# Kernel tuning notes

Hardware: AMD Instinct MI355X
Metric: run time of the kernel (lower is better)

Reference implementation:

```python
import jax, jax.numpy as jnp
from jax import lax

D_MODEL = 1024
BATCH = 2
SEQ = 8192
DEPTH = 2

GRID_W = 64
CTX_LEN = 256
N_EVEN = (DEPTH + 1) // 2
N_ODD = DEPTH // 2
N_MOD = 6
EPS = 1e-6
NEG = -1e30
D_LRU = D_MODEL // 2
LRU_HEADS = 8
LRU_HEAD_DIM = D_LRU // LRU_HEADS
LRU_C = 8.0
CONV_A_W = 4
D_SC = D_MODEL // 2
CONV_B_W = 3
RC_IN_WIDTH = 2 * D_LRU + 3 * D_SC
HEAD_DIM = 64
N_Q_HEADS = D_MODEL // HEAD_DIM
N_KV_HEADS = 4
GQA_GROUP = N_Q_HEADS // N_KV_HEADS
D_Q = N_Q_HEADS * HEAD_DIM
D_KV = N_KV_HEADS * HEAD_DIM
WINDOW = 128
BLOCK = 128
ROPE_BASE = 10000.0
ROPE_FREQS = HEAD_DIM // 4
D_FF = -(-8 * D_MODEL // (3 * 256)) * 256


def rmsnorm(x, g):
    x32 = x.astype(jnp.float32)
    y = x32 * lax.rsqrt(jnp.mean(x32 * x32, axis=-1, keepdims=True) + EPS)
    return (y * g.astype(jnp.float32)).astype(x.dtype)


def modulate(h, shift, scale):
    return h * (1 + scale) + shift


def swiglu(h, w_in, w_out):
    g, u = jnp.split(h @ w_in, 2, axis=-1)
    return (jax.nn.silu(g) * u) @ w_out


def depthwise_conv(x, w, pad):
    return lax.conv_general_dilated(
        x, w[:, None, :], window_strides=(1,), padding=[pad],
        dimension_numbers=('NWC', 'WIO', 'NWC'), feature_group_count=x.shape[-1])


def block_diag(x, w, b):
    B_, T, _ = x.shape
    xh = x.reshape(B_, T, LRU_HEADS, LRU_HEAD_DIM)
    return (jnp.einsum('bthi,hij->bthj', xh, w) + b).reshape(B_, T, D_LRU)


def rglru_coeffs(xc, r_w, r_b, i_w, i_b, lam):
    r = jax.nn.sigmoid(block_diag(xc, r_w, r_b).astype(jnp.float32))
    ig = jax.nn.sigmoid(block_diag(xc, i_w, i_b).astype(jnp.float32))
    log_a = -LRU_C * r * jax.nn.softplus(-lam.astype(jnp.float32))
    a = jnp.exp(log_a)
    mult = jnp.sqrt(jnp.maximum(-jnp.expm1(2.0 * log_a), 1e-12))
    return a, mult * ig * xc.astype(jnp.float32)


def _lin_combine(left, right):
    a_l, b_l = left
    a_r, b_r = right
    return a_r * a_l, a_r * b_l + b_r


def linear_scan(a, b, h0):
    a_cum, b_cum = lax.associative_scan(_lin_combine, (a, b), axis=1)
    h = a_cum * h0[:, None, :] + b_cum
    return h, h[:, -1]


def bidir_rglru(xc_c, xc_l, r_w, r_b, i_w, i_b, lam):
    outs_c, outs_l = [], []
    for d in range(2):
        ac, bc = rglru_coeffs(xc_c, r_w[d], r_b[d], i_w[d], i_b[d], lam[d])
        al, bl = rglru_coeffs(xc_l, r_w[d], r_b[d], i_w[d], i_b[d], lam[d])
        if d == 1:
            ac, bc, al, bl = (jnp.flip(t, axis=1) for t in (ac, bc, al, bl))
        hc, hc_last = linear_scan(ac, bc, jnp.zeros_like(ac[:, 0]))
        hl, _ = linear_scan(al, bl, hc_last)
        if d == 1:
            hc, hl = jnp.flip(hc, axis=1), jnp.flip(hl, axis=1)
        outs_c.append(hc)
        outs_l.append(hl)
    return outs_c[0] + outs_c[1], outs_l[0] + outs_l[1]


def rc_mixer(hc, hl, w_in, conv_a_w, conv_a_b, r_w, r_b, i_w, i_b, lam, conv_b_w, w_out, ctx_out):
    splits = [D_LRU, 2 * D_LRU, 2 * D_LRU + D_SC, 2 * D_LRU + 2 * D_SC]
    xa_c, ga_c, bg_c, cg_c, v_c = jnp.split(hc @ w_in, splits, axis=-1)
    xa_l, ga_l, bg_l, cg_l, v_l = jnp.split(hl @ w_in, splits, axis=-1)
    xa_c = depthwise_conv(xa_c, conv_a_w, (2, 1)) + conv_a_b
    xa_l = depthwise_conv(xa_l, conv_a_w, (2, 1)) + conv_a_b
    hsum_c, hsum_l = bidir_rglru(xa_c, xa_l, r_w, r_b, i_w, i_b, lam)

    def merge(hsum, ga, bg, cg, v):
        ya = hsum.astype(ga.dtype) * jax.nn.gelu(ga)
        yb = bg * depthwise_conv(cg * v, conv_b_w, (1, 1))
        return jnp.concatenate([ya, yb], axis=-1) @ w_out

    yl = merge(hsum_l, ga_l, bg_l, cg_l, v_l)
    yc = merge(hsum_c, ga_c, bg_c, cg_c, v_c) if ctx_out else None
    return yc, yl


def rope_2d(x, cos, sin):
    S = x.shape[1]
    bshape = (1, S) + (1,) * (x.ndim - 3) + (2, ROPE_FREQS)
    c, s = cos.reshape(bshape), sin.reshape(bshape)
    xr = x.reshape(x.shape[:-1] + (2, 2, ROPE_FREQS))
    x1, x2 = xr[..., 0, :], xr[..., 1, :]
    out = jnp.stack([x1 * c - x2 * s, x2 * c + x1 * s], axis=-2)
    return out.reshape(x.shape)


def attn_mixer(hc, hl, w_qkv, sink, w_out, cos, sin, ctx_out):
    B_, S, _ = hl.shape
    T = hc.shape[1]
    nb = S // BLOCK
    scale = HEAD_DIM ** -0.5

    def qkv(h):
        L = h.shape[1]
        q, k, v = jnp.split(h @ w_qkv, [D_Q, D_Q + D_KV], axis=-1)
        return (q.reshape(B_, L, N_KV_HEADS, GQA_GROUP, HEAD_DIM),
                k.reshape(B_, L, N_KV_HEADS, HEAD_DIM),
                v.reshape(B_, L, N_KV_HEADS, HEAD_DIM))

    ql, kl, vl = qkv(hl)
    qc, kc, vc = qkv(hc)
    ql, kl = rope_2d(ql, cos, sin), rope_2d(kl, cos, sin)
    sink32 = sink.astype(jnp.float32).reshape(N_KV_HEADS, GQA_GROUP, 1, 1)

    qb = ql.reshape(B_, nb, BLOCK, N_KV_HEADS, GQA_GROUP, HEAD_DIM) * scale

    def band(t):
        tb = t.reshape(B_, nb, BLOCK, N_KV_HEADS, HEAD_DIM)
        tp = jnp.pad(tb, ((0, 0), (1, 1), (0, 0), (0, 0), (0, 0)))
        return jnp.concatenate([tp[:, :-2], tp[:, 1:-1], tp[:, 2:]], axis=2)

    kw, vw = band(kl), band(vl)
    qi = jnp.arange(BLOCK)[:, None]
    kj = jnp.arange(3 * BLOCK)[None, :]
    in_window = jnp.abs(kj - BLOCK - qi) <= WINDOW
    kblk = jnp.arange(nb)[:, None] + (jnp.arange(3 * BLOCK) // BLOCK)[None, :] - 1
    valid = (kblk >= 0) & (kblk < nb)
    mask = in_window[None] & valid[:, None, :]

    s_win = jnp.einsum('bnqhgd,bnkhd->bnhgqk', qb, kw).astype(jnp.float32)
    s_win = jnp.where(mask[None, :, None, None], s_win, NEG)
    s_ctx = jnp.einsum('bnqhgd,bchd->bnhgqc', qb, kc).astype(jnp.float32)
    m = jnp.maximum(jnp.maximum(s_win.max(-1, keepdims=True), s_ctx.max(-1, keepdims=True)), sink32)
    e_win = jnp.exp(s_win - m)
    e_ctx = jnp.exp(s_ctx - m)
    denom = e_win.sum(-1, keepdims=True) + e_ctx.sum(-1, keepdims=True) + jnp.exp(sink32 - m)
    o = (jnp.einsum('bnhgqk,bnkhd->bnhgqd', e_win.astype(vl.dtype), vw)
         + jnp.einsum('bnhgqc,bchd->bnhgqd', e_ctx.astype(vl.dtype), vc))
    o = (o / denom.astype(o.dtype)).transpose(0, 1, 4, 2, 3, 5).reshape(B_, S, D_Q)
    yl = o @ w_out

    yc = None
    if ctx_out:
        sc = jnp.einsum('bihgd,bjhd->bhgij', qc * scale, kc).astype(jnp.float32)
        mc = jnp.maximum(sc.max(-1, keepdims=True), sink32)
        ec = jnp.exp(sc - mc)
        dc = ec.sum(-1, keepdims=True) + jnp.exp(sink32 - mc)
        oc = jnp.einsum('bhgij,bjhd->bhgid', ec.astype(vc.dtype), vc) / dc.astype(vc.dtype)
        yc = oc.transpose(0, 3, 1, 2, 4).reshape(B_, T, D_Q) @ w_out
    return yc, yl


def setup_inputs(seed: int = 0) -> dict:
    key = jax.random.key(seed)
    ks = iter(jax.random.split(key, 40))
    D = D_MODEL

    def nrm(shape, scale):
        return jax.random.normal(next(ks), shape, jnp.float32) * scale

    a_c = jax.random.uniform(next(ks), (N_EVEN, 2, D_LRU), jnp.float32, minval=0.9, maxval=0.999)
    sig = a_c ** (1.0 / LRU_C)
    rc_lambda = jnp.log(sig) - jnp.log1p(-sig)
    return {
        "x": nrm((BATCH, SEQ, D), 1.0),
        "c": nrm((BATCH, D), 1.0),
        "ctx": nrm((BATCH, CTX_LEN, D), 1.0),
        "c_ctx": nrm((D,), 1.0),
        "ada_w": nrm((DEPTH, D, N_MOD * D), 0.5 * D ** -0.5),
        "ada_b": nrm((DEPTH, N_MOD * D), 0.02),
        "norm_mix_g": 1.0 + nrm((DEPTH, D), 0.05),
        "norm_ffn_g": 1.0 + nrm((DEPTH, D), 0.05),
        "norm_final_g": 1.0 + nrm((D,), 0.05),
        "ffn_w_in": nrm((DEPTH, D, 2 * D_FF), D ** -0.5),
        "ffn_w_out": nrm((DEPTH, D_FF, D), D_FF ** -0.5),
        "rc_w_in": nrm((N_EVEN, D, RC_IN_WIDTH), D ** -0.5),
        "rc_conv_a_w": nrm((N_EVEN, CONV_A_W, D_LRU), CONV_A_W ** -0.5),
        "rc_conv_a_b": nrm((N_EVEN, D_LRU), 0.02),
        "rc_gate_r_w": nrm((N_EVEN, 2, LRU_HEADS, LRU_HEAD_DIM, LRU_HEAD_DIM), LRU_HEAD_DIM ** -0.5),
        "rc_gate_r_b": nrm((N_EVEN, 2, LRU_HEADS, LRU_HEAD_DIM), 0.02),
        "rc_gate_i_w": nrm((N_EVEN, 2, LRU_HEADS, LRU_HEAD_DIM, LRU_HEAD_DIM), LRU_HEAD_DIM ** -0.5),
        "rc_gate_i_b": nrm((N_EVEN, 2, LRU_HEADS, LRU_HEAD_DIM), 0.02),
        "rc_lambda": rc_lambda,
        "rc_conv_b_w": nrm((N_EVEN, CONV_B_W, D_SC), CONV_B_W ** -0.5),
        "rc_w_out": nrm((N_EVEN, D_LRU + D_SC, D), (D_LRU + D_SC) ** -0.5),
        "at_w_qkv": nrm((N_ODD, D, D_Q + 2 * D_KV), D ** -0.5),
        "at_sink": nrm((N_ODD, N_Q_HEADS), 0.5),
        "at_w_out": nrm((N_ODD, D_Q, D), D_Q ** -0.5),
    }


def reference(x, c, ctx, c_ctx, ada_w, ada_b, norm_mix_g, norm_ffn_g, norm_final_g,
              ffn_w_in, ffn_w_out, rc_w_in, rc_conv_a_w, rc_conv_a_b, rc_gate_r_w, rc_gate_r_b,
              rc_gate_i_w, rc_gate_i_b, rc_lambda, rc_conv_b_w, rc_w_out,
              at_w_qkv, at_sink, at_w_out):
    S = x.shape[1]
    ROWS = S // GRID_W
    row = jnp.repeat(jnp.arange(ROWS), GRID_W).astype(jnp.float32)
    col = jnp.tile(jnp.arange(GRID_W), ROWS).astype(jnp.float32)
    inv_freq = ROPE_BASE ** (-jnp.arange(ROPE_FREQS, dtype=jnp.float32) / ROPE_FREQS)
    ang = jnp.stack([row[:, None] * inv_freq, col[:, None] * inv_freq], axis=1)
    cos, sin = jnp.cos(ang).astype(x.dtype), jnp.sin(ang).astype(x.dtype)

    silu_c = jax.nn.silu(c)
    silu_cc = jax.nn.silu(c_ctx)
    xl, xc = x, ctx
    for i in range(DEPTH):
        last = i == DEPTH - 1
        j = i // 2
        mod_l = jnp.split((silu_c @ ada_w[i] + ada_b[i])[:, None, :], N_MOD, axis=-1)
        mod_c = jnp.split(silu_cc @ ada_w[i] + ada_b[i], N_MOD, axis=-1)
        sh1_l, sc1_l, g1_l, sh2_l, sc2_l, g2_l = mod_l
        sh1_c, sc1_c, g1_c, sh2_c, sc2_c, g2_c = mod_c

        hl = modulate(rmsnorm(xl, norm_mix_g[i]), sh1_l, sc1_l)
        hc = modulate(rmsnorm(xc, norm_mix_g[i]), sh1_c, sc1_c)
        if i % 2 == 0:
            yc, yl = rc_mixer(hc, hl, rc_w_in[j], rc_conv_a_w[j], rc_conv_a_b[j],
                              rc_gate_r_w[j], rc_gate_r_b[j], rc_gate_i_w[j], rc_gate_i_b[j],
                              rc_lambda[j], rc_conv_b_w[j], rc_w_out[j], not last)
        else:
            yc, yl = attn_mixer(hc, hl, at_w_qkv[j], at_sink[j], at_w_out[j], cos, sin, not last)

        xl = xl + g1_l * yl
        hl = modulate(rmsnorm(xl, norm_ffn_g[i]), sh2_l, sc2_l)
        xl = xl + g2_l * swiglu(hl, ffn_w_in[i], ffn_w_out[i])
        if not last:
            xc = xc + g1_c * yc
            hc = modulate(rmsnorm(xc, norm_ffn_g[i]), sh2_c, sc2_c)
            xc = xc + g2_c * swiglu(hc, ffn_w_in[i], ffn_w_out[i])
    return rmsnorm(xl, norm_final_g)
```

## Files before the change

### kernel.hip

```cpp
#include <hip/hip_runtime.h>
#include <hip/hip_cooperative_groups.h>
#include <cstdio>
#include <cstdint>
namespace cg = cooperative_groups;
namespace pg8 {
#define PG8_LAS __attribute__((address_space(3)))
typedef unsigned short bf16_t;
typedef short bf16x8 __attribute__((ext_vector_type(8)));
typedef float f32x4 __attribute__((ext_vector_type(4)));
typedef unsigned u32x4 __attribute__((ext_vector_type(4)));
constexpr int BM = 256, BK = 64, HALF = 128, HTB = HALF * BK * 2  , STAGE_BYTES = 8 * HTB, NXCD = 8, WGM = 8;

__host__ __device__ __forceinline__ int lds_byte(int r, int c) { const int st = (r >> 4) * 2 + (c >> 5), rr = r & 15, cc = c & 31, ob = rr * 64 + cc * 2; return st * 1024 + (ob ^ (((ob >> 9) & 1) << 5)); }
__host__ __device__ __forceinline__ void stage_rc(int b, int& R, int& C) { const int st = b / 1024, sb = b % 1024, swz = sb ^ (((sb >> 9) & 1) << 5); R = (st >> 1) * 16 + swz / 64; C = (st & 1) * 32 + (swz % 64) / 2; }
__host__ __device__ __forceinline__ int perm32(int rho) { const int n = rho >> 4, i = rho & 15; return 8 * (i >> 2) + 4 * n + (i & 3); }

struct Unit { int pm, pn, ord; };
struct Gemm { const bf16_t* A; const bf16_t* Bt; int M, N, K; };

struct StaticOrder {
    int nM, nN, nwg, G, c;
    __host__ __device__ void init(int M, int N, int G_, int c_) { nM = M / BM; nN = N / BM; nwg = nM * nN; G = G_; c = c_; }
    __host__ __device__ bool next(int i, Unit& u) const {
        const long L = (long)i * G + c; if (L >= nwg) return false;
        int wgid = (int)L; { const int q = nwg / NXCD, r = nwg % NXCD, xcd = wgid % NXCD, off = wgid / NXCD; wgid = (xcd < r ? xcd * (q + 1) : r * (q + 1) + (xcd - r) * q) + off; }
        const int nig = WGM * nN, gid = wgid / nig, fm = gid * WGM, gsz = (nM - fm) < WGM ? (nM - fm) : WGM;
        u.pm = fm + ((wgid % nig) % gsz); u.pn = (wgid % nig) / gsz; return true;
    }
    __device__ __forceinline__ void a_ready(const Unit&) const {}
    __device__ __forceinline__ void done(const Unit&) const {}
};
template <class Epi, class Sched, bool ALIGN_EPI = false, bool SP2 = false>
__device__ __forceinline__ void gemm_phase(PG8_LAS unsigned char* lds, const Gemm g, const Sched& S, const Epi& E) {
    const int tid = threadIdx.x, wid = __builtin_amdgcn_readfirstlane(tid >> 6), lane = tid & 63, wr = wid >> 2, wc = wid & 3, fr = lane & 15, fq = lane >> 4;
    const int K = g.K, nt = K / BK;
    unsigned voffA[2], voffB[2];
#pragma unroll
    for (int i = 0; i < 2; ++i) { int R, C; stage_rc(tid * 16 + i * 8192, R, C); const int Rb = Epi::PERM ? ((R & ~31) + perm32(R & 31)) : R;
        voffA[i] = (unsigned)(R * K + C) * 2u; voffB[i] = (unsigned)(Rb * K + C) * 2u; }
    const size_t kstep = (size_t)(BK * 2);
    const size_t hstep = (size_t)HALF * K * 2;
    const size_t tstep = 2 * hstep;
    const unsigned ldsw = (unsigned)wid * 1024u;
    const int aoff = lds_byte(wr * 64 + fr, fq * 8), boff = lds_byte(wc * 32 + fr, fq * 8);
#define PG8_SA(b, h) (((b) * 2 + (h)) * HTB)
#define PG8_SB(b, h) ((4 + (b) * 2 + (h)) * HTB)
#define PG8_STAGE(bufoff, gbase, voff) do { _Pragma("unroll") for (int _i = 0; _i < 2; ++_i) \
        __builtin_amdgcn_global_load_lds((const unsigned*)((const char*)(gbase) + (voff)[_i]), (PG8_LAS unsigned*)(lds + (bufoff) + ldsw + _i * 8192), 16, 0, 0); } while (0)
#define PG8_LDA(dst, b, h) do { _Pragma("unroll") for (int m = 0; m < 4; ++m) _Pragma("unroll") for (int k = 0; k < 2; ++k) dst[m][k] = *(const PG8_LAS bf16x8*)(lds + PG8_SA(b, h) + aoff + m * 2048 + k * 1024); } while (0)
#define PG8_LDB(dst, b, h) do { _Pragma("unroll") for (int n = 0; n < 2; ++n) _Pragma("unroll") for (int k = 0; k < 2; ++k) dst[n][k] = *(const PG8_LAS bf16x8*)(lds + PG8_SB(b, h) + boff + n * 2048 + k * 1024); } while (0)
#define PG8_MMA(ai, bj, At, Bt) do { __builtin_amdgcn_s_setprio(1); _Pragma("unroll") for (int m = 0; m < 4; ++m) _Pragma("unroll") for (int n = 0; n < 2; ++n) _Pragma("unroll") for (int k = 0; k < 2; ++k) \
        acc[ai][bj][m][n] = __builtin_amdgcn_mfma_f32_16x16x32_bf16(Bt[n][k], At[m][k], acc[ai][bj][m][n], 0, 0, 0); __builtin_amdgcn_s_setprio(0); } while (0)
#define PG8_WAIT_V(n) asm volatile("s_waitcnt vmcnt(" #n ")" ::: "memory")
#define PG8_WAIT_L(n) asm volatile("s_waitcnt lgkmcnt(" #n ")" ::: "memory")
#define PG8_BAR __builtin_amdgcn_s_barrier()
#define PG8_SCHED __builtin_amdgcn_sched_barrier(0)
    Unit cur, nxt; int ui = 0;
    if (!S.next(0, cur)) return; cur.ord = 0;
// ... 103 lines not shown

constexpr int DM = 1024, NB = 2, SEQ = 8192, CTX = 256;
constexpr int ML = NB * SEQ, MC = NB * CTX, MT = ML + MC;
constexpr int DFF = 2816, RCW = 2560, NQKV = 1536, DLRU = 512;
constexpr int NCH = 264;
constexpr int NWAVES = 8;
constexpr float LOG2E = 1.4426950408889634f;
constexpr float QSCALE = 0.125f * LOG2E;

constexpr size_t MiB = 1u << 20;
constexpr size_t WS_WRCIN = 0, WS_WRCOUT = 5 * MiB, WS_WFIN0 = 7 * MiB, WS_WFIN1 = 18 * MiB, WS_WFOUT0 = 29 * MiB, WS_WFOUT1 = 29 * MiB + 5632 * 1024,
                 WS_WQKV = 40 * MiB, WS_WAOUT = 43 * MiB;
constexpr size_t WS_SMALL = 45 * MiB;
constexpr size_t WS_GW = WS_SMALL, WS_MOD = WS_SMALL + 256 * 1024, WS_ROPEC = WS_SMALL + 512 * 1024, WS_ROPES = WS_ROPEC + 8192, WS_SP8 = WS_ROPES + 8192,
                 WS_SUMA = WS_SMALL + 1 * MiB, WS_SUMB = WS_SMALL + 3 * MiB + 256 * 1024, WS_HIN = WS_SMALL + 5 * MiB + 512 * 1024;
constexpr size_t WS_HB = 53 * MiB;
constexpr size_t WS_X = 86 * MiB;
constexpr size_t WS_R1 = 152 * MiB;
constexpr size_t WS_Q = WS_R1, WS_KV = WS_R1 + 33 * MiB, WS_O = WS_KV + 17 * MiB;
constexpr size_t WS_SSP = 244 * MiB;
constexpr size_t WS_BV = 246 * MiB, WS_GM = 247 * MiB;
constexpr size_t WS_BTAIL = 235 * MiB;
constexpr size_t WS_CTL = 243 * MiB, CTL_BYTES = 65536;
constexpr size_t WS_END = 248 * MiB;
static_assert(WS_O + (size_t)ML * DM * 2 <= WS_CTL && WS_R1 + (size_t)MT * DFF * 2 <= WS_CTL, "ws map");
static_assert(WS_SUMB - WS_SUMA >= (size_t)NB * NCH * 2 * DLRU * 4 && WS_HIN + (size_t)NB * NCH * 2 * DLRU * 4 <= WS_HB, "ws small map");

constexpr int LDS_BYTES = 147456;

struct Args { const float* in[24]; float* out; unsigned char* ws; int ph_lo, ph_hi; };

DI unsigned pk2(float lo, float hi) { f32x2_t v = {lo, hi}; bf16x2_t b = __builtin_convertvector(v, bf16x2_t); return __builtin_bit_cast(unsigned, b); }
DI float bflo(unsigned u) { return __uint_as_float(u << 16); }
DI float bfhi(unsigned u) { return __uint_as_float(u & 0xffff0000u); }
DI f32x4 unpack4(u32x2 u) { return (f32x4){bflo(u.x), bfhi(u.x), bflo(u.y), bfhi(u.y)}; }
DI u32x2 pack4(f32x4 v) { u32x2 r; r.x = pk2(v[0], v[1]); r.y = pk2(v[2], v[3]); return r; }
DI float wave_sum(float v) {
#pragma unroll
    for (int o = 1; o < 64; o <<= 1) v += __shfl_xor(v, o);
    return v;
}
DI float fast_exp(float x) { return __builtin_amdgcn_exp2f(x * LOG2E); }
DI float sigmoidf_(float x) { return __builtin_amdgcn_rcpf(1.f + fast_exp(-x)); }
DI float siluf_(float x) { return x * sigmoidf_(x); }
DI float gelu_tanh(float x) { const float u = 0.7978845608028654f * (x + 0.044715f * x * x * x); return x * __builtin_amdgcn_rcpf(1.f + fast_exp(-2.f * u)); }
DI int bsel(int row) { return row < SEQ ? 0 : (row < ML ? 1 : 2); }

// ... 443 lines not shown
    for (int k = 0; k < 3; ++k) { w[k][0] = *(const f32x4*)(convB + k * DLRU + 8 * lane); w[k][1] = *(const f32x4*)(convB + k * DLRU + 8 * lane + 4); }
    for (int tile = gw; tile < MT / 8; tile += NGW) {
        const int row0 = tile * 8;
        const int seq0 = row0 < ML ? (row0 & ~(SEQ - 1)) : ML + ((row0 - ML) & ~(CTX - 1)), seqlen = row0 < ML ? SEQ : CTX;
        const bf16* up = U + (size_t)row0 * RCW + 8 * lane;
        u32x4 cgr[10], vr[10], bgr[8];
#pragma unroll
        for (int i = 0; i < 10; ++i) { const int r = row0 - 1 + i; const bool ok = (r >= seq0) && (r < seq0 + seqlen); const bf16* q = up + (ptrdiff_t)(ok ? i - 1 : 0) * RCW;
            cgr[i] = *(const u32x4*)(q + 3 * DLRU); vr[i] = *(const u32x4*)(q + 4 * DLRU); if (!ok) { cgr[i] = (u32x4){0u, 0u, 0u, 0u}; } }
#pragma unroll
        for (int i = 0; i < 8; ++i) bgr[i] = *(const u32x4*)(up + (size_t)i * RCW + 2 * DLRU);
        f32x4 p[10][2];
#pragma unroll
        for (int i = 0; i < 10; ++i) { p[i][0] = unpack4((u32x2){cgr[i].x, cgr[i].y}) * unpack4((u32x2){vr[i].x, vr[i].y}); p[i][1] = unpack4((u32x2){cgr[i].z, cgr[i].w}) * unpack4((u32x2){vr[i].z, vr[i].w}); }
#pragma unroll
        for (int i = 0; i < 8; ++i) {
            const f32x4 o0 = unpack4((u32x2){bgr[i].x, bgr[i].y}) * (w[0][0] * p[i][0] + w[1][0] * p[i + 1][0] + w[2][0] * p[i + 2][0]);
            const f32x4 o1 = unpack4((u32x2){bgr[i].z, bgr[i].w}) * (w[0][1] * p[i][1] + w[1][1] * p[i + 1][1] + w[2][1] * p[i + 2][1]);
            const u32x2 q0 = pack4(o0), q1 = pack4(o1);
            *(u32x4*)(Y + (size_t)(row0 + i) * DM + DLRU + 8 * lane) = (u32x4){q0.x, q0.y, q1.x, q1.y}; }
    }
}

DI void attn_phase(const Args& a, LAS unsigned char* lds, int tid, int lane, int wave) {
    unsigned char* ws = a.ws;
    const bf16* Q = (const bf16*)(ws + WS_Q); const bf16* KV = (const bf16*)(ws + WS_KV);
    bf16* O = (bf16*)(ws + WS_O);
    const float* sink = a.in[22];
    const int r32 = lane & 31, hi = lane >> 5, srow = tid >> 3, sch = tid & 7;
    constexpr int TB = 64 * 144;
    for (int u = blockIdx.x; u < NB * 128 * 4; u += gridDim.x) {
        const int hk = u & 3, q64 = (u >> 2) & 127, b = u >> 9;
        const int head = hk * 4 + (wave >> 1);
        const int qrow = q64 * 64 + (wave & 1) * 32 + r32;
        bf16x8 qr[4];
#pragma unroll
        for (int d0 = 0; d0 < 4; ++d0) qr[d0] = *(const bf16x8*)(Q + (size_t)(b * SEQ + qrow) * DM + head * 64 + 16 * d0 + 8 * hi);
        const int kt_lo = q64 - 2 < 0 ? 0 : q64 - 2, kt_hi = q64 + 2 > 127 ? 127 : q64 + 2, nwin = kt_hi - kt_lo + 1, nt = nwin + 4;
        float m = sink[head] * LOG2E, l = (hi == 0) ? 1.f : 0.f;
        f32x16 o[2];
#pragma unroll
        for (int i = 0; i < 16; ++i) { o[0][i] = 0.f; o[1][i] = 0.f; }
        u32x4 kreg, vreg;
#define ATT_LOAD(t) do { const int rowk_ = ((t) < nwin) ? (b * SEQ + (kt_lo + (t)) * 64 + srow) : (ML + b * CTX + ((t) - nwin) * 64 + srow); \
            const bf16* kp_ = KV + (size_t)rowk_ * 512 + hk * 64 + sch * 8; kreg = *(const u32x4*)kp_; vreg = *(const u32x4*)(kp_ + 256); } while (0)
#define ATT_STORE(buf) do { *(LAS u32x4*)(lds + (buf) * 2 * TB + srow * 144 + sch * 16) = kreg; \
            LAS bf16* vt_ = (LAS bf16*)(lds + (buf) * 2 * TB + TB + (sch * 8) * 144 + srow * 2); \
            vt_[0 * 72] = (bf16)(vreg.x & 0xffffu); vt_[1 * 72] = (bf16)(vreg.x >> 16); vt_[2 * 72] = (bf16)(vreg.y & 0xffffu); vt_[3 * 72] = (bf16)(vreg.y >> 16); \
            vt_[4 * 72] = (bf16)(vreg.z & 0xffffu); vt_[5 * 72] = (bf16)(vreg.z >> 16); vt_[6 * 72] = (bf16)(vreg.w & 0xffffu); vt_[7 * 72] = (bf16)(vreg.w >> 16); } while (0)
        ATT_LOAD(0); ATT_STORE(0);
        __syncthreads();
        for (int t = 0; t < nt; ++t) {
            const int buf = t & 1;
            if (t + 1 < nt) ATT_LOAD(t + 1);
            const LAS unsigned char* kb_ = lds + buf * 2 * TB; const LAS unsigned char* vb_ = kb_ + TB;
            f32x16 p[2];
#pragma unroll
            for (int i = 0; i < 16; ++i) { p[0][i] = 0.f; p[1][i] = 0.f; }
#pragma unroll
            for (int sub = 0; sub < 2; ++sub)
#pragma unroll
                for (int d0 = 0; d0 < 4; ++d0) { const bf16x8 kf = *(const LAS bf16x8*)(kb_ + (32 * sub + r32) * 144 + (16 * d0 + 8 * hi) * 2);
                    p[sub] = __builtin_amdgcn_mfma_f32_32x32x16_bf16(kf, qr[d0], p[sub], 0, 0, 0); }
            if (t < nwin) { const int kt = kt_lo + t;
                if (kt == q64 - 2 || kt == q64 + 2) {
#pragma unroll
                    for (int sub = 0; sub < 2; ++sub)
#pragma unroll
                        for (int r = 0; r < 16; ++r) { const int kpos = kt * 64 + 32 * sub + (r & 3) + 8 * (r >> 2) + 4 * hi; const int df = kpos - qrow;
                            if (df > 128 || df < -128) p[sub][r] = -1e30f; }
                } }
            float mx = p[0][0];
#pragma unroll
            for (int r = 1; r < 16; ++r) mx = fmaxf(mx, p[0][r]);
#pragma unroll
            for (int r = 0; r < 16; ++r) mx = fmaxf(mx, p[1][r]);
            mx = fmaxf(mx, __shfl_xor(mx, 32));
            const float mnew = fmaxf(m, mx), sc = __builtin_amdgcn_exp2f(m - mnew); m = mnew;
            float ls = 0.f;
#pragma unroll
            for (int sub = 0; sub < 2; ++sub)
#pragma unroll
                for (int r = 0; r < 16; ++r) { const float e = __builtin_amdgcn_exp2f(p[sub][r] - m); p[sub][r] = e; ls += e; }
            l = l * sc + ls;
#pragma unroll
            for (int i = 0; i < 16; ++i) { o[0][i] *= sc; o[1][i] *= sc; }
            bf16x8 pb[4];
#pragma unroll
            for (int ks = 0; ks < 4; ++ks) { const int sub = ks >> 1, r0 = 8 * (ks & 1);
                u32x4 w; w.x = pk2(p[sub][r0], p[sub][r0 + 1]); w.y = pk2(p[sub][r0 + 2], p[sub][r0 + 3]); w.z = pk2(p[sub][r0 + 4], p[sub][r0 + 5]); w.w = pk2(p[sub][r0 + 6], p[sub][r0 + 7]);
                pb[ks] = __builtin_bit_cast(bf16x8, w); }
#pragma unroll
            for (int dt = 0; dt < 2; ++dt)
#pragma unroll
                for (int ks = 0; ks < 4; ++ks) { const LAS unsigned char* vp = vb_ + (32 * dt + r32) * 144 + (16 * ks + 4 * hi) * 2;
                    const u32x2 lo = *(const LAS u32x2*)vp, hi2 = *(const LAS u32x2*)(vp + 16);
                    u32x4 w; w.x = lo.x; w.y = lo.y; w.z = hi2.x; w.w = hi2.y;
                    o[dt] = __builtin_amdgcn_mfma_f32_32x32x16_bf16(__builtin_bit_cast(bf16x8, w), pb[ks], o[dt], 0, 0, 0); }
            if (t + 1 < nt) ATT_STORE(buf ^ 1);
            __syncthreads();
        }
#undef ATT_LOAD
#undef ATT_STORE
        const float lt = l + __shfl_xor(l, 32), inv = 1.0f / lt;
        bf16* op = O + (size_t)(b * SEQ + qrow) * DM + head * 64;
#pragma unroll
        for (int dt = 0; dt < 2; ++dt)
#pragma unroll
            for (int rq = 0; rq < 4; ++rq) { f32x4 v = {o[dt][4 * rq] * inv, o[dt][4 * rq + 1] * inv, o[dt][4 * rq + 2] * inv, o[dt][4 * rq + 3] * inv};
                *(u32x2*)(op + 32 * dt + 8 * rq + 4 * hi) = pack4(v); }
    }
}

#define XB_TMO      128
#define XB_XCNT(j)  (256  + 64 * (j))
#define XB_XSUB(j)  (1280 + 64 * (j))
#define XB_XGEN(j)  (2304 + 64 * (j))
#define XB_TOP      3328
#define XB_TOPGEN   3392
#define XCD_BAR_WORDS 3456
#define XB_SPIN_CAP (1u << 18)

__device__ __forceinline__ unsigned xb_ld(unsigned* p)              { return __hip_atomic_load(p, __ATOMIC_RELAXED, __HIP_MEMORY_SCOPE_AGENT); }
__device__ __forceinline__ unsigned xb_add(unsigned* p, unsigned v) { return __hip_atomic_fetch_add(p, v, __ATOMIC_RELAXED, __HIP_MEMORY_SCOPE_AGENT); }
__device__ __forceinline__ unsigned xb_xcc_id() { return (unsigned)__builtin_amdgcn_s_getreg((3 << 11) | 20) & 0xFu; }
#define XB_SPIN(cond, bar) do { unsigned _sp = 0; while (cond) { __builtin_amdgcn_s_sleep(1); \
    if ((++_sp & 255u) == 0u) { if (xb_ld(&(bar)[XB_TMO])) break; if (_sp > XB_SPIN_CAP) { atomicAdd(&(bar)[XB_TMO], 1u); break; } } } } while (0)

struct XcdBarrier {
    unsigned* bar; unsigned x;
    volatile LAS unsigned* st;
};

// ... 25 lines not shown
        unsigned nloc = b.st[0], nx = b.st[1];
        if (nloc == 0u) { xcd_barrier_complete(bar, b.x, nloc, nx); b.st[0] = nloc; b.st[1] = nx; }
        const unsigned old = xb_add(&bar[XB_XSUB(b.x)], 1u);
        const unsigned gen = old / nloc;
        if (old + 1u == (gen + 1u) * nloc) {
            __builtin_amdgcn_fence(__ATOMIC_RELEASE, "agent");
            asm volatile("s_waitcnt vmcnt(0)" ::: "memory");
            const unsigned og = xb_add(&bar[XB_TOP], 1u);
            const unsigned tg = og / nx;
            if (og + 1u == (tg + 1u) * nx) xb_add(&bar[XB_TOPGEN], 1u);
            else XB_SPIN(xb_ld(&bar[XB_TOPGEN]) == tg, bar);
            __builtin_amdgcn_fence(__ATOMIC_ACQUIRE, "agent");
            xb_add(&bar[XB_XGEN(b.x)], 1u);
            asm volatile("s_waitcnt vmcnt(0)" ::: "memory");
        } else {
            XB_SPIN(xb_ld(&bar[XB_XGEN(b.x)]) == gen, bar);
            __builtin_amdgcn_fence(__ATOMIC_ACQUIRE, "agent");
            asm volatile("s_waitcnt vmcnt(0)" ::: "memory");
        }
    }
    __syncthreads();
}

constexpr int N_PHASES = 18;
__global__ void __launch_bounds__(NWAVES * 64, 2) fwd_kernel(Args a) {
    extern __shared__ __attribute__((aligned(16))) unsigned char lds_raw[];
    LAS unsigned char* lds = (LAS unsigned char*)lds_raw;
    cg::grid_group grid = cg::this_grid();
    const int tid = threadIdx.x, lane = tid & 63, wave = __builtin_amdgcn_readfirstlane(tid >> 6);
    unsigned char* ws = a.ws;
    const int lo = a.ph_lo, hi = a.ph_hi, G = gridDim.x, bx = blockIdx.x;
#ifndef PHASE_MASK
#define PHASE_MASK 0x3ffff
#endif
#define IN(k) (((PHASE_MASK >> (k)) & 1) && lo <= (k) && (k) < hi)
    {
        if (tid < 64) ((LAS unsigned*)(lds + 131072))[tid] = 0u;
        __syncthreads();
    }
    XcdBarrier bar = xcd_barrier_post((unsigned*)(ws + WS_CTL), (volatile LAS unsigned*)(lds + 131072 + 64));
    if (a.ph_lo < 0) grid.sync();
#define GSYNC() xcd_barrier(bar)
#define SEAM(k) do { if (IN(k) && (k) + 1 < hi) GSYNC(); } while (0)
#ifndef RPT_MASK
#define RPT_MASK 0
#endif
#ifndef RPT_N
#define RPT_N 1
#endif
#ifndef EXTRA_SYNCS
#define EXTRA_SYNCS 0
#endif
#define PHASE(k, ...) do { if (IN(k)) { __VA_ARGS__; if ((RPT_MASK >> (k)) & 1) { for (int rp_ = 0; rp_ < RPT_N; ++rp_) { GSYNC(); __VA_ARGS__; } } } SEAM(k); } while (0)
    bf16* HB = (bf16*)(ws + WS_HB); float* X = (float*)(ws + WS_X);
    bf16* U = (bf16*)(ws + WS_R1); bf16* FH = (bf16*)(ws + WS_R1);
    const float* MOD = (const float*)(ws + WS_MOD); const float* GM = (const float*)(ws + WS_GM); const float* BV = (const float*)(ws + WS_BV); float* SSP = (float*)(ws + WS_SSP);
    const float* xin = a.in[0]; const float* ctxin = a.in[2];

    PHASE(0, prologue(a, lds, tid, lane, wave););
    PHASE(1, norm_mod_phase(xin, ctxin, MT, a.in[6], MOD, 0, 1, HB, wave, lane); aux_phase(a, tid, wave, lane););
    PHASE(2, pg8::Gemm g{HB, (const bf16*)(ws + WS_WRCIN), MT, RCW, DM}; pg8::StaticOrder S; S.init(MT, RCW, G, bx);
        EpiStore E{U, RCW}; pg8::gemm_phase<EpiStore, pg8::StaticOrder, true, true>(lds, g, S, E););
    PHASE(3, rg1_phase(a, lds, tid, lane, wave););
    PHASE(4, rg_carry_phase(a, lds, wave, lane); sc_phase(a, wave, lane););
    PHASE(5, rg3_phase(a, wave, lane););
    PHASE(6, pg8::Gemm g{HB, (const bf16*)(ws + WS_WRCOUT), MT, DM, DM}; pg8::StaticOrder S; S.init(MT, DM, G, bx);
        EpiResid E{xin, ctxin, X, MOD + 2 * 1024, (bf16*)a.out, GM, SSP}; pg8::gemm_phase<EpiResid, pg8::StaticOrder, true, true>(lds, g, S, E););
    PHASE(8, pg8::Gemm g{(const bf16*)a.out, (const bf16*)(ws + WS_WFIN0), MT, 2 * DFF, DM}; pg8::StaticOrder S; S.init(MT, 2 * DFF, G, bx);
        rstd_table(lds, SSP, S, tid); EpiSwiGLU E{FH, DFF, lds, BV}; pg8::gemm_phase<EpiSwiGLU, pg8::StaticOrder, true, true>(lds, g, S, E););
    PHASE(9, pg8::Gemm g{FH, (const bf16*)(ws + WS_WFOUT0), MT, DM, DFF}; pg8::StaticOrder S; S.init(MT, DM, G, bx);
        EpiResid E{X, X + (size_t)ML * DM, X, MOD + 5 * 1024, HB, GM + 3072, SSP}; pg8::gemm_phase<EpiResid, pg8::StaticOrder, true, true>(lds, g, S, E););
    const float* MOD1 = MOD + 3 * 6144;
    PHASE(11, pg8::Gemm g{HB, (const bf16*)(ws + WS_WQKV), MT, NQKV, DM}; pg8::StaticOrder S; S.init(MT, NQKV, G, bx);
        EpiQKV E{(bf16*)(ws + WS_Q), (bf16*)(ws + WS_KV), (const float*)(ws + WS_ROPEC), (const float*)(ws + WS_ROPES), lds, BV + 3 * 2 * DFF}; rstd_table(lds, SSP, S, tid);
        pg8::gemm_phase<EpiQKV, pg8::StaticOrder, true, true>(lds, g, S, E););
    PHASE(12, attn_phase(a, lds, tid, lane, wave););
    PHASE(13, pg8::Gemm g{(const bf16*)(ws + WS_O), (const bf16*)(ws + WS_WAOUT), ML, DM, DM}; pg8::StaticOrder S; S.init(ML, DM, G, bx);
        EpiResid E{X, X + (size_t)ML * DM, X, MOD1 + 2 * 1024, HB, GM + 2 * 3072, SSP}; pg8::gemm_phase<EpiResid, pg8::StaticOrder, true, true>(lds, g, S, E););
    PHASE(15, pg8::Gemm g{HB, (const bf16*)(ws + WS_WFIN1), ML, 2 * DFF, DM}; pg8::StaticOrder S; S.init(ML, 2 * DFF, G, bx);
        rstd_table(lds, SSP, S, tid); EpiSwiGLU E{FH, DFF, lds, BV + 2 * 3 * 2 * DFF}; pg8::gemm_phase<EpiSwiGLU, pg8::StaticOrder, true, true>(lds, g, S, E););
    PHASE(16, pg8::Gemm g{FH, (const bf16*)(ws + WS_WFOUT1), ML, DM, DFF}; pg8::StaticOrder S; S.init(ML, DM, G, bx);
        EpiResid E{X, X + (size_t)ML * DM, X, MOD1 + 5 * 1024, nullptr, nullptr, nullptr}; pg8::gemm_phase<EpiResid, pg8::StaticOrder, true, true>(lds, g, S, E););
    PHASE(17, final_norm_phase(X, a.in[8], a.out, wave, lane););
    for (int es_ = 0; es_ < EXTRA_SYNCS; ++es_) GSYNC();
#undef IN
#undef SEAM
}

#ifndef MK_MULTI
#define MK_MULTI 0
#endif
extern "C" void kernel_launch(void* const* d_in, const int* in_sizes, int n_in, void* d_out, int out_size, void* d_ws, size_t ws_size, hipStream_t stream) {
    static int grid = 0;
    if (grid == 0) {
// ... 23 lines not shown
```

Measured before the change: 1.254 ms.

## Overlap context FFN-out split-K with FFN-in tail and pipeline attention units

```diff
diff --git a/kernel.hip b/kernel.hip
--- a/kernel.hip
+++ b/kernel.hip
@@ -16,7 +16,7 @@
 __host__ __device__ __forceinline__ int perm32(int rho) { const int n = rho >> 4, i = rho & 15; return 8 * (i >> 2) + 4 * n + (i & 3); }
 
 struct Unit { int pm, pn, ord; };
-struct Gemm { const bf16_t* A; const bf16_t* Bt; int M, N, K; };
+struct Gemm { const bf16_t* A; const bf16_t* Bt; int M, N, K, ld; };
 
 struct StaticOrder {
     int nM, nN, nwg, G, c;
@@ -33,7 +33,7 @@
 template <class Epi, class Sched, bool ALIGN_EPI = false, bool SP2 = false>
 __device__ __forceinline__ void gemm_phase(PG8_LAS unsigned char* lds, const Gemm g, const Sched& S, const Epi& E) {
     const int tid = threadIdx.x, wid = __builtin_amdgcn_readfirstlane(tid >> 6), lane = tid & 63, wr = wid >> 2, wc = wid & 3, fr = lane & 15, fq = lane >> 4;
-    const int K = g.K, nt = K / BK;
+    const int nt = g.K / BK, K = g.ld ? g.ld : g.K;
     unsigned voffA[2], voffB[2];
 #pragma unroll
     for (int i = 0; i < 2; ++i) { int R, C; stage_rc(tid * 16 + i * 8192, R, C); const int Rb = Epi::PERM ? ((R & ~31) + perm32(R & 31)) : R;
@@ -183,7 +183,9 @@
 constexpr size_t WS_BV = 246 * MiB, WS_GM = 247 * MiB;
 constexpr size_t WS_BTAIL = 235 * MiB;
 constexpr size_t WS_CTL = 243 * MiB, CTL_BYTES = 65536;
-constexpr size_t WS_END = 248 * MiB;
+constexpr size_t WS_PART = 248 * MiB;
+constexpr size_t WS_END = 256 * MiB;
+constexpr int CTL_CTXCNT = 4096;
 static_assert(WS_O + (size_t)ML * DM * 2 <= WS_CTL && WS_R1 + (size_t)MT * DFF * 2 <= WS_CTL, "ws map");
 static_assert(WS_SUMB - WS_SUMA >= (size_t)NB * NCH * 2 * DLRU * 4 && WS_HIN + (size_t)NB * NCH * 2 * DLRU * 4 <= WS_HB, "ws small map");
 
@@ -673,93 +675,115 @@
     }
 }
 
+constexpr int ATT_TB = 64 * 144;
+DI int att_nt(int u) { const int q64 = (u >> 2) & 127; const int lo = q64 - 2 < 0 ? 0 : q64 - 2, hi = q64 + 2 > 127 ? 127 : q64 + 2; return hi - lo + 1 + 4; }
+DI void att_load(const bf16* KV, int u, int t, int srow, int sch, u32x4& kreg, u32x4& vreg) {
+    const int hk = u & 3, q64 = (u >> 2) & 127, b = u >> 9;
+    const int kt_lo = q64 - 2 < 0 ? 0 : q64 - 2, kt_hi = q64 + 2 > 127 ? 127 : q64 + 2, nwin = kt_hi - kt_lo + 1;
+    const int rowk = (t < nwin) ? (b * SEQ + (kt_lo + t) * 64 + srow) : (ML + b * CTX + (t - nwin) * 64 + srow);
+    const bf16* kp = KV + (size_t)rowk * 512 + hk * 64 + sch * 8; kreg = *(const u32x4*)kp; vreg = *(const u32x4*)(kp + 256);
+}
+DI void att_store(LAS unsigned char* base, int srow, int sch, const u32x4& kreg, const u32x4& vreg) {
+    *(LAS u32x4*)(base + srow * 144 + sch * 16) = kreg;
+    LAS bf16* vt = (LAS bf16*)(base + ATT_TB + (sch * 8) * 144 + srow * 2);
+    vt[0 * 72] = (bf16)(vreg.x & 0xffffu); vt[1 * 72] = (bf16)(vreg.x >> 16); vt[2 * 72] = (bf16)(vreg.y & 0xffffu); vt[3 * 72] = (bf16)(vreg.y >> 16);
+    vt[4 * 72] = (bf16)(vreg.z & 0xffffu); vt[5 * 72] = (bf16)(vreg.z >> 16); vt[6 * 72] = (bf16)(vreg.w & 0xffffu); vt[7 * 72] = (bf16)(vreg.w >> 16);
+}
+DI void att_tile(const LAS unsigned char* kb_, const bf16x8 (&qr)[4], float& m, float& l, f32x16 (&o)[2], bool edge, int kt, int qrow, int r32, int hi) {
+    const LAS unsigned char* vb_ = kb_ + ATT_TB;
+    f32x16 p[2];
+#pragma unroll
+    for (int i = 0; i < 16; ++i) { p[0][i] = 0.f; p[1][i] = 0.f; }
+#pragma unroll
+    for (int sub = 0; sub < 2; ++sub)
+#pragma unroll
+        for (int d0 = 0; d0 < 4; ++d0) { const bf16x8 kf = *(const LAS bf16x8*)(kb_ + (32 * sub + r32) * 144 + (16 * d0 + 8 * hi) * 2);
+            p[sub] = __builtin_amdgcn_mfma_f32_32x32x16_bf16(kf, qr[d0], p[sub], 0, 0, 0); }
+    if (edge) {
+#pragma unroll
+        for (int sub = 0; sub < 2; ++sub)
+#pragma unroll
+            for (int r = 0; r < 16; ++r) { const int kpos = kt * 64 + 32 * sub + (r & 3) + 8 * (r >> 2) + 4 * hi; const int df = kpos - qrow;
+                if (df > 128 || df < -128) p[sub][r] = -1e30f; }
+    }
+    float mx = p[0][0];
+#pragma unroll
+    for (int r = 1; r < 16; ++r) mx = fmaxf(mx, p[0][r]);
+#pragma unroll
+    for (int r = 0; r < 16; ++r) mx = fmaxf(mx, p[1][r]);
+    mx = fmaxf(mx, __shfl_xor(mx, 32));
+    const float mnew = fmaxf(m, mx), sc = __builtin_amdgcn_exp2f(m - mnew); m = mnew;
+    float ls = 0.f;
+#pragma unroll
+    for (int sub = 0; sub < 2; ++sub)
+#pragma unroll
+        for (int r = 0; r < 16; ++r) { const float e = __builtin_amdgcn_exp2f(p[sub][r] - m); p[sub][r] = e; ls += e; }
+    l = l * sc + ls;
+#pragma unroll
+    for (int i = 0; i < 16; ++i) { o[0][i] *= sc; o[1][i] *= sc; }
+    bf16x8 pb[4];
+#pragma unroll
+    for (int ks = 0; ks < 4; ++ks) { const int sub = ks >> 1, r0 = 8 * (ks & 1);
+        u32x4 w; w.x = pk2(p[sub][r0], p[sub][r0 + 1]); w.y = pk2(p[sub][r0 + 2], p[sub][r0 + 3]); w.z = pk2(p[sub][r0 + 4], p[sub][r0 + 5]); w.w = pk2(p[sub][r0 + 6], p[sub][r0 + 7]);
+        pb[ks] = __builtin_bit_cast(bf16x8, w); }
+#pragma unroll
+    for (int dt = 0; dt < 2; ++dt)
+#pragma unroll
+        for (int ks = 0; ks < 4; ++ks) { const LAS unsigned char* vp = vb_ + (32 * dt + r32) * 144 + (16 * ks + 4 * hi) * 2;
+            const u32x2 lo = *(const LAS u32x2*)vp, hi2 = *(const LAS u32x2*)(vp + 16);
+            u32x4 w; w.x = lo.x; w.y = lo.y; w.z = hi2.x; w.w = hi2.y;
+            o[dt] = __builtin_amdgcn_mfma_f32_32x32x16_bf16(__builtin_bit_cast(bf16x8, w), pb[ks], o[dt], 0, 0, 0); }
+}
 DI void attn_phase(const Args& a, LAS unsigned char* lds, int tid, int lane, int wave) {
     unsigned char* ws = a.ws;
     const bf16* Q = (const bf16*)(ws + WS_Q); const bf16* KV = (const bf16*)(ws + WS_KV);
     bf16* O = (bf16*)(ws + WS_O);
     const float* sink = a.in[22];
     const int r32 = lane & 31, hi = lane >> 5, srow = tid >> 3, sch = tid & 7;
-    constexpr int TB = 64 * 144;
-    for (int u = blockIdx.x; u < NB * 128 * 4; u += gridDim.x) {
-        const int hk = u & 3, q64 = (u >> 2) & 127, b = u >> 9;
-        const int head = hk * 4 + (wave >> 1);
-        const int qrow = q64 * 64 + (wave & 1) * 32 + r32;
-        bf16x8 qr[4];
-#pragma unroll
-        for (int d0 = 0; d0 < 4; ++d0) qr[d0] = *(const bf16x8*)(Q + (size_t)(b * SEQ + qrow) * DM + head * 64 + 16 * d0 + 8 * hi);
-        const int kt_lo = q64 - 2 < 0 ? 0 : q64 - 2, kt_hi = q64 + 2 > 127 ? 127 : q64 + 2, nwin = kt_hi - kt_lo + 1, nt = nwin + 4;
-        float m = sink[head] * LOG2E, l = (hi == 0) ? 1.f : 0.f;
-        f32x16 o[2];
-#pragma unroll
-        for (int i = 0; i < 16; ++i) { o[0][i] = 0.f; o[1][i] = 0.f; }
-        u32x4 kreg, vreg;
-#define ATT_LOAD(t) do { const int rowk_ = ((t) < nwin) ? (b * SEQ + (kt_lo + (t)) * 64 + srow) : (ML + b * CTX + ((t) - nwin) * 64 + srow); \
-            const bf16* kp_ = KV + (size_t)rowk_ * 512 + hk * 64 + sch * 8; kreg = *(const u32x4*)kp_; vreg = *(const u32x4*)(kp_ + 256); } while (0)
-#define ATT_STORE(buf) do { *(LAS u32x4*)(lds + (buf) * 2 * TB + srow * 144 + sch * 16) = kreg; \
-            LAS bf16* vt_ = (LAS bf16*)(lds + (buf) * 2 * TB + TB + (sch * 8) * 144 + srow * 2); \
-            vt_[0 * 72] = (bf16)(vreg.x & 0xffffu); vt_[1 * 72] = (bf16)(vreg.x >> 16); vt_[2 * 72] = (bf16)(vreg.y & 0xffffu); vt_[3 * 72] = (bf16)(vreg.y >> 16); \
-            vt_[4 * 72] = (bf16)(vreg.z & 0xffffu); vt_[5 * 72] = (bf16)(vreg.z >> 16); vt_[6 * 72] = (bf16)(vreg.w & 0xffffu); vt_[7 * 72] = (bf16)(vreg.w >> 16); } while (0)
-        ATT_LOAD(0); ATT_STORE(0);
+    const int G = gridDim.x, NU = NB * 128 * 4;
+    const int u0 = blockIdx.x;
+    if (u0 >= NU) return;
+    for (int ubase = u0; ubase < NU; ubase += 4 * G) {
+        const int c1 = att_nt(ubase);
+        const int c2 = c1 + ((ubase + G < NU) ? att_nt(ubase + G) : 0);
+        const int c3 = c2 + ((ubase + 2 * G < NU) ? att_nt(ubase + 2 * G) : 0);
+        const int T = c3 + ((ubase + 3 * G < NU) ? att_nt(ubase + 3 * G) : 0);
+#define ATT_DECODE(g, uu, tt) do { const int i_ = ((g) >= c1) + ((g) >= c2) + ((g) >= c3); uu = ubase + i_ * G; tt = (g) - (i_ == 0 ? 0 : (i_ == 1 ? c1 : (i_ == 2 ? c2 : c3))); } while (0)
+        u32x4 k0, v0, k1, v1;
+        { att_load(KV, ubase, 0, srow, sch, k0, v0); if (T > 1) { int uu, tt; ATT_DECODE(1, uu, tt); att_load(KV, uu, tt, srow, sch, k1, v1); } }
+        int cu = ubase, ct = 0, cnt = c1;
+        bf16x8 qr[4], qn[4];
+        float m, l; f32x16 o[2];
+#define ATT_QLOAD(dst, uu) do { const int hk_ = (uu) & 3, q64_ = ((uu) >> 2) & 127, b_ = (uu) >> 9; const int head_ = hk_ * 4 + (wave >> 1), qrow_ = q64_ * 64 + (wave & 1) * 32 + r32; \
+            _Pragma("unroll") for (int d0 = 0; d0 < 4; ++d0) dst[d0] = *(const bf16x8*)(Q + (size_t)(b_ * SEQ + qrow_) * DM + head_ * 64 + 16 * d0 + 8 * hi); } while (0)
+#define ATT_INIT(uu) do { const int head_ = ((uu) & 3) * 4 + (wave >> 1); m = sink[head_] * LOG2E; l = (hi == 0) ? 1.f : 0.f; \
+            _Pragma("unroll") for (int i = 0; i < 16; ++i) { o[0][i] = 0.f; o[1][i] = 0.f; } } while (0)
+        ATT_QLOAD(qr, cu); ATT_INIT(cu);
+        att_store(lds, srow, sch, k0, v0);
         __syncthreads();
-        for (int t = 0; t < nt; ++t) {
-            const int buf = t & 1;
-            if (t + 1 < nt) ATT_LOAD(t + 1);
-            const LAS unsigned char* kb_ = lds + buf * 2 * TB; const LAS unsigned char* vb_ = kb_ + TB;
-            f32x16 p[2];
-#pragma unroll
-            for (int i = 0; i < 16; ++i) { p[0][i] = 0.f; p[1][i] = 0.f; }
-#pragma unroll
-            for (int sub = 0; sub < 2; ++sub)
-#pragma unroll
-                for (int d0 = 0; d0 < 4; ++d0) { const bf16x8 kf = *(const LAS bf16x8*)(kb_ + (32 * sub + r32) * 144 + (16 * d0 + 8 * hi) * 2);
-                    p[sub] = __builtin_amdgcn_mfma_f32_32x32x16_bf16(kf, qr[d0], p[sub], 0, 0, 0); }
-            if (t < nwin) { const int kt = kt_lo + t;
-                if (kt == q64 - 2 || kt == q64 + 2) {
-#pragma unroll
-                    for (int sub = 0; sub < 2; ++sub)
-#pragma unroll
-                        for (int r = 0; r < 16; ++r) { const int kpos = kt * 64 + 32 * sub + (r & 3) + 8 * (r >> 2) + 4 * hi; const int df = kpos - qrow;
-                            if (df > 128 || df < -128) p[sub][r] = -1e30f; }
-                } }
-            float mx = p[0][0];
-#pragma unroll
-            for (int r = 1; r < 16; ++r) mx = fmaxf(mx, p[0][r]);
-#pragma unroll
-            for (int r = 0; r < 16; ++r) mx = fmaxf(mx, p[1][r]);
-            mx = fmaxf(mx, __shfl_xor(mx, 32));
-            const float mnew = fmaxf(m, mx), sc = __builtin_amdgcn_exp2f(m - mnew); m = mnew;
-            float ls = 0.f;
-#pragma unroll
-            for (int sub = 0; sub < 2; ++sub)
-#pragma unroll
-                for (int r = 0; r < 16; ++r) { const float e = __builtin_amdgcn_exp2f(p[sub][r] - m); p[sub][r] = e; ls += e; }
-            l = l * sc + ls;
-#pragma unroll
-            for (int i = 0; i < 16; ++i) { o[0][i] *= sc; o[1][i] *= sc; }
-            bf16x8 pb[4];
-#pragma unroll
-            for (int ks = 0; ks < 4; ++ks) { const int sub = ks >> 1, r0 = 8 * (ks & 1);
-                u32x4 w; w.x = pk2(p[sub][r0], p[sub][r0 + 1]); w.y = pk2(p[sub][r0 + 2], p[sub][r0 + 3]); w.z = pk2(p[sub][r0 + 4], p[sub][r0 + 5]); w.w = pk2(p[sub][r0 + 6], p[sub][r0 + 7]);
-                pb[ks] = __builtin_bit_cast(bf16x8, w); }
-#pragma unroll
-            for (int dt = 0; dt < 2; ++dt)
-#pragma unroll
-                for (int ks = 0; ks < 4; ++ks) { const LAS unsigned char* vp = vb_ + (32 * dt + r32) * 144 + (16 * ks + 4 * hi) * 2;
-                    const u32x2 lo = *(const LAS u32x2*)vp, hi2 = *(const LAS u32x2*)(vp + 16);
-                    u32x4 w; w.x = lo.x; w.y = lo.y; w.z = hi2.x; w.w = hi2.y;
-                    o[dt] = __builtin_amdgcn_mfma_f32_32x32x16_bf16(__builtin_bit_cast(bf16x8, w), pb[ks], o[dt], 0, 0, 0); }
-            if (t + 1 < nt) ATT_STORE(buf ^ 1);
-            __syncthreads();
+#define ATT_ITER(f, KL, VL, KS, VS, CB, SB) do { \
+            if ((f) + 2 < T) { int uu_, tt_; ATT_DECODE((f) + 2, uu_, tt_); att_load(KV, uu_, tt_, srow, sch, KL, VL); } \
+            const bool last_ = (ct == cnt - 1); const bool more_ = last_ && ((f) + 1 < T); \
+            if (more_) ATT_QLOAD(qn, cu + G); \
+            { const int q64_ = (cu >> 2) & 127; const int kt_lo_ = q64_ - 2 < 0 ? 0 : q64_ - 2; const int nwin_ = cnt - 4; const int kt_ = kt_lo_ + ct; \
+              const bool edge_ = (ct < nwin_) && (kt_ == q64_ - 2 || kt_ == q64_ + 2); \
+              att_tile(lds + (CB) * 2 * ATT_TB, qr, m, l, o, edge_, kt_, q64_ * 64 + (wave & 1) * 32 + r32, r32, hi); } \
+            if ((f) + 1 < T) att_store(lds + (SB) * 2 * ATT_TB, srow, sch, KS, VS); \
+            __syncthreads(); \
+            if (last_) { const int hk_ = cu & 3, q64_ = (cu >> 2) & 127, b_ = cu >> 9; const int head_ = hk_ * 4 + (wave >> 1), qrow_ = q64_ * 64 + (wave & 1) * 32 + r32; \
+                const float lt_ = l + __shfl_xor(l, 32), inv_ = 1.0f / lt_; bf16* op_ = O + (size_t)(b_ * SEQ + qrow_) * DM + head_ * 64; \
+                _Pragma("unroll") for (int dt = 0; dt < 2; ++dt) _Pragma("unroll") for (int rq = 0; rq < 4; ++rq) { \
+                    f32x4 v_ = {o[dt][4 * rq] * inv_, o[dt][4 * rq + 1] * inv_, o[dt][4 * rq + 2] * inv_, o[dt][4 * rq + 3] * inv_}; *(u32x2*)(op_ + 32 * dt + 8 * rq + 4 * hi) = pack4(v_); } \
+                if (more_) { cu += G; ct = 0; cnt = att_nt(cu); _Pragma("unroll") for (int d0 = 0; d0 < 4; ++d0) qr[d0] = qn[d0]; ATT_INIT(cu); } } \
+            else { ++ct; } } while (0)
+        for (int f = 0; f < T; f += 2) {
+            ATT_ITER(f, k0, v0, k1, v1, 0, 1);
+            if (f + 1 < T) ATT_ITER(f + 1, k1, v1, k0, v0, 1, 0);
         }
-#undef ATT_LOAD
-#undef ATT_STORE
-        const float lt = l + __shfl_xor(l, 32), inv = 1.0f / lt;
-        bf16* op = O + (size_t)(b * SEQ + qrow) * DM + head * 64;
-#pragma unroll
-        for (int dt = 0; dt < 2; ++dt)
-#pragma unroll
-            for (int rq = 0; rq < 4; ++rq) { f32x4 v = {o[dt][4 * rq] * inv, o[dt][4 * rq + 1] * inv, o[dt][4 * rq + 2] * inv, o[dt][4 * rq + 3] * inv};
-                *(u32x2*)(op + 32 * dt + 8 * rq + 4 * hi) = pack4(v); }
+#undef ATT_ITER
+#undef ATT_QLOAD
+#undef ATT_INIT
+#undef ATT_DECODE
     }
 }
 
@@ -831,6 +855,61 @@
     __syncthreads();
 }
 
+DI void static_unit(int L, int nM, int nN, pg8::Unit& u) {
+    const int nwg = nM * nN; int wgid = L; { const int q = nwg / pg8::NXCD, r = nwg % pg8::NXCD, xcd = wgid % pg8::NXCD, off = wgid / pg8::NXCD; wgid = (xcd < r ? xcd * (q + 1) : r * (q + 1) + (xcd - r) * q) + off; }
+    const int nig = pg8::WGM * nN, gid = wgid / nig, fm = gid * pg8::WGM, gsz = (nM - fm) < pg8::WGM ? (nM - fm) : pg8::WGM;
+    u.pm = fm + ((wgid % nig) % gsz); u.pn = (wgid % nig) / gsz;
+}
+constexpr int FIN_NN = 2 * DFF / 256, FIN_CTX_UNITS = 2 * FIN_NN, FIN_LAT_UNITS = 64 * FIN_NN;
+struct CtxFirstOrder {
+    int G, c, lane; unsigned* cnt;
+    DI bool next(int i, pg8::Unit& u) const {
+        const int L = i * G + c; if (L >= FIN_CTX_UNITS + FIN_LAT_UNITS) return false;
+        if (L < FIN_CTX_UNITS) { u.pm = 64 + L / FIN_NN; u.pn = L % FIN_NN; } else static_unit(L - FIN_CTX_UNITS, 64, FIN_NN, u);
+        return true;
+    }
+    DI void a_ready(const pg8::Unit&) const {}
+    DI void done(const pg8::Unit& u) const { if (u.pm >= 64) { __threadfence(); if (lane == 0) __hip_atomic_fetch_add(cnt, 1u, __ATOMIC_RELAXED, __HIP_MEMORY_SCOPE_AGENT); } }
+};
+struct OneUnit {
+    int pm, pn;
+    DI bool next(int i, pg8::Unit& u) const { if (i) return false; u.pm = pm; u.pn = pn; return true; }
+    DI void a_ready(const pg8::Unit&) const {}
+    DI void done(const pg8::Unit&) const {}
+};
+struct EpiPartial {
+    static constexpr bool PERM = false, AFTER_DRAIN = false;
+    float* P;
+    DI void operator()(const f32x4 (&acc)[2][2][4][2], const pg8::Unit& u, int wr, int wc, int fr, int fq) const {
+        const int col0 = u.pn * 256 + wc * 32 + 4 * fq;
+#pragma unroll
+        for (int ai = 0; ai < 2; ++ai)
+#pragma unroll
+            for (int m = 0; m < 4; ++m) { float* op = P + (size_t)(u.pm * 256 + ai * 128 + wr * 64 + m * 16 + fr) * DM + col0;
+#pragma unroll
+                for (int bj = 0; bj < 2; ++bj)
+#pragma unroll
+                    for (int n = 0; n < 2; ++n) *(f32x4*)(op + bj * 128 + n * 16) = acc[ai][bj][m][n]; }
+    }
+};
+DI void ctx_ffn_finish(const Args& a, int wave, int lane) {
+    unsigned char* ws = a.ws;
+    const int rc = blockIdx.x * NWAVES + wave;
+    if (rc >= MC || blockIdx.x * NWAVES >= MC + NWAVES) return;
+    const float* P = (const float*)(ws + WS_PART) + (size_t)rc * DM; float* X = (float*)(ws + WS_X) + (size_t)(ML + rc) * DM;
+    const float* gate = (const float*)(ws + WS_MOD) + (size_t)2 * 6144 + 5 * 1024; const float* gm = (const float*)(ws + WS_GM) + 3072 + 2 * 1024;
+    bf16* hb = (bf16*)(ws + WS_HB) + (size_t)(ML + rc) * DM; float* ssp = (float*)(ws + WS_SSP) + (size_t)(ML + rc) * 16;
+    float ss = 0.f;
+#pragma unroll
+    for (int j = 0; j < 4; ++j) { const int c = 4 * (lane + 64 * j);
+        const f32x4 p0 = *(const f32x4*)(P + c), p1 = *(const f32x4*)(P + (size_t)MC * DM + c), p2 = *(const f32x4*)(P + (size_t)2 * MC * DM + c), p3 = *(const f32x4*)(P + (size_t)3 * MC * DM + c);
+        const f32x4 xn = *(const f32x4*)(X + c) + *(const f32x4*)(gate + c) * (((p0 + p1) + p2) + p3);
+        *(f32x4*)(X + c) = xn; ss += (xn[0] * xn[0] + xn[1] * xn[1]) + (xn[2] * xn[2] + xn[3] * xn[3]);
+        *(u32x2*)(hb + c) = pack4(xn * *(const f32x4*)(gm + c)); }
+    ss = wave_sum(ss);
+    if (lane < 16) ssp[lane] = lane == 0 ? ss : 0.f;
+}
+
 constexpr int N_PHASES = 18;
 __global__ void __launch_bounds__(NWAVES * 64, 2) fwd_kernel(Args a) {
     extern __shared__ __attribute__((aligned(16))) unsigned char lds_raw[];
@@ -875,10 +954,26 @@
     PHASE(5, rg3_phase(a, wave, lane););
     PHASE(6, pg8::Gemm g{HB, (const bf16*)(ws + WS_WRCOUT), MT, DM, DM}; pg8::StaticOrder S; S.init(MT, DM, G, bx);
         EpiResid E{xin, ctxin, X, MOD + 2 * 1024, (bf16*)a.out, GM, SSP}; pg8::gemm_phase<EpiResid, pg8::StaticOrder, true, true>(lds, g, S, E););
-    PHASE(8, pg8::Gemm g{(const bf16*)a.out, (const bf16*)(ws + WS_WFIN0), MT, 2 * DFF, DM}; pg8::StaticOrder S; S.init(MT, 2 * DFF, G, bx);
-        rstd_table(lds, SSP, S, tid); EpiSwiGLU E{FH, DFF, lds, BV}; pg8::gemm_phase<EpiSwiGLU, pg8::StaticOrder, true, true>(lds, g, S, E););
-    PHASE(9, pg8::Gemm g{FH, (const bf16*)(ws + WS_WFOUT0), MT, DM, DFF}; pg8::StaticOrder S; S.init(MT, DM, G, bx);
-        EpiResid E{X, X + (size_t)ML * DM, X, MOD + 5 * 1024, HB, GM + 3072, SSP}; pg8::gemm_phase<EpiResid, pg8::StaticOrder, true, true>(lds, g, S, E););
+    PHASE(8, pg8::Gemm g{(const bf16*)a.out, (const bf16*)(ws + WS_WFIN0), MT, 2 * DFF, DM, 0}; CtxFirstOrder S{G, bx, lane, (unsigned*)(ws + WS_CTL) + CTL_CTXCNT};
+        rstd_table(lds, SSP, S, tid); EpiSwiGLU E{FH, DFF, lds, BV}; pg8::gemm_phase<EpiSwiGLU, CtxFirstOrder, true, true>(lds, g, S, E);
+        {
+            const int nfull = (FIN_CTX_UNITS + FIN_LAT_UNITS) % G, su = bx - nfull;
+            if (nfull != 0 && G - nfull >= 32 && su >= 0 && su < 32) {
+                if (tid == 0) { unsigned* cnt = (unsigned*)(ws + WS_CTL) + CTL_CTXCNT; unsigned sp = 0;
+                    while (__hip_atomic_load(cnt, __ATOMIC_RELAXED, __HIP_MEMORY_SCOPE_AGENT) < 8u * FIN_CTX_UNITS) { __builtin_amdgcn_s_sleep(2); if (++sp > (1u << 22)) break; }
+                    __builtin_amdgcn_fence(__ATOMIC_ACQUIRE, "agent"); asm volatile("s_waitcnt vmcnt(0)" ::: "memory"); }
+                __syncthreads();
+                const int sl = su & 3, cu_ = su >> 2, k0 = sl < 2 ? sl * 768 : 1536 + (sl - 2) * 640, klen = sl < 2 ? 768 : 640;
+                pg8::Gemm g2{FH + (size_t)ML * DFF + k0, (const bf16*)(ws + WS_WFOUT0) + k0, MC, DM, klen, DFF}; OneUnit S2{cu_ >> 2, cu_ & 3};
+                EpiPartial E2{(float*)(ws + WS_PART) + (size_t)sl * MC * DM}; pg8::gemm_phase<EpiPartial, OneUnit, true, true>(lds, g2, S2, E2);
+            }
+        });
+    PHASE(9, const int nfull9 = (FIN_CTX_UNITS + FIN_LAT_UNITS) % G; const bool split9 = nfull9 != 0 && G - nfull9 >= 32;
+        if (split9) { ctx_ffn_finish(a, wave, lane);
+            pg8::Gemm g{FH, (const bf16*)(ws + WS_WFOUT0), ML, DM, DFF, 0}; pg8::StaticOrder S; S.init(ML, DM, G, bx);
+            EpiResid E{X, X + (size_t)ML * DM, X, MOD + 5 * 1024, HB, GM + 3072, SSP}; pg8::gemm_phase<EpiResid, pg8::StaticOrder, true, true>(lds, g, S, E); }
+        else { pg8::Gemm g{FH, (const bf16*)(ws + WS_WFOUT0), MT, DM, DFF, 0}; pg8::StaticOrder S; S.init(MT, DM, G, bx);
+            EpiResid E{X, X + (size_t)ML * DM, X, MOD + 5 * 1024, HB, GM + 3072, SSP}; pg8::gemm_phase<EpiResid, pg8::StaticOrder, true, true>(lds, g, S, E); });
     const float* MOD1 = MOD + 3 * 6144;
     PHASE(11, pg8::Gemm g{HB, (const bf16*)(ws + WS_WQKV), MT, NQKV, DM}; pg8::StaticOrder S; S.init(MT, NQKV, G, bx);
         EpiQKV E{(bf16*)(ws + WS_Q), (bf16*)(ws + WS_KV), (const float*)(ws + WS_ROPEC), (const float*)(ws + WS_ROPES), lds, BV + 3 * 2 * DFF}; rstd_table(lds, SSP, S, tid);
```

Measured after the change: 1.229 ms. -2.0%, faster.
